# Kernel optimization log

Hardware: AMD Instinct MI355X
Metric: run time of the kernel (lower is better)

Reference implementation:

```python
import math
import jax
import jax.numpy as jnp
from jax import lax

D_MODEL = 1024
BATCH = 16
SEQ = 4096
DEPTH = 2

MEM_LEN = 256
N_EVEN = (DEPTH + 1) // 2
N_ODD = DEPTH // 2
NORM_EPS = 1e-6

RW_HEAD_DIM = 64
RW_DIM = D_MODEL // 2
RW_HEADS = RW_DIM // RW_HEAD_DIM
RW_DECAY_RANK = 64
RW_A_RANK = 64
RW_GATE_RANK = 128
RW_GN_EPS = 64e-5
RW_PROJ = 3 * RW_DIM + RW_DECAY_RANK + RW_A_RANK + RW_GATE_RANK

SSD_HEAD_DIM = 64
SSD_DIM = D_MODEL // 2
SSD_HEADS = SSD_DIM // SSD_HEAD_DIM
SSD_GROUPS = 2
SSD_STATE = 128
SSD_CONV = 3
SSD_CHUNK = 128
SSD_CONV_DIM = SSD_DIM + 2 * SSD_GROUPS * SSD_STATE
SSD_PROJ = SSD_DIM + SSD_CONV_DIM + SSD_HEADS

AB_PROJ = RW_PROJ + SSD_PROJ
AB_OUT = RW_DIM + SSD_DIM

HG_HEADS = 8
HG_KEY_DIM = 128
HG_VAL_DIM = D_MODEL // HG_HEADS
HG_KEY_WIDTH = HG_HEADS * HG_KEY_DIM
HG_VAL_WIDTH = HG_HEADS * HG_VAL_DIM
HG_CHUNK = 64
HG_PROJ = 3 * HG_KEY_WIDTH + 2 * HG_VAL_WIDTH

XA_HEADS = 4
XA_HEAD_DIM = D_MODEL // XA_HEADS
FFN_DIM = ((8 * D_MODEL + 3 * 256 - 1) // (3 * 256)) * 256


def rms_norm(x, gain):
    xf = x.astype(jnp.float32)
    y = xf * lax.rsqrt(jnp.mean(xf * xf, axis=-1, keepdims=True) + NORM_EPS)
    return (y * gain.astype(jnp.float32)).astype(x.dtype)


def flip_time(z):
    return jnp.flip(z, axis=1)


def centred_shift(z):
    prev = jnp.pad(z[:, :-1], ((0, 0), (1, 0), (0, 0)))
    nxt = jnp.pad(z[:, 1:], ((0, 0), (0, 1), (0, 0)))
    return 0.5 * (prev + nxt)


def centred_depthwise_conv(u, w, b):
    out = lax.conv_general_dilated(
        u, w[:, None, :].astype(u.dtype), window_strides=(1,),
        padding=[(SSD_CONV // 2, SSD_CONV // 2)],
        dimension_numbers=('NWC', 'WIO', 'NWC'), feature_group_count=u.shape[-1])
    return out + b.astype(u.dtype)


def rwkv7_scan(r, w, k, v, kk, a):
    nb, _, nh, n = r.shape

    def step(state, inp):
        r_t, w_t, k_t, v_t, kk_t, a_t = inp
        sa = jnp.einsum('bhvk,bhk->bhv', state, -kk_t)
        state = (state * w_t[:, :, None, :]
                 + sa[..., None] * (kk_t * a_t)[:, :, None, :]
                 + v_t[..., None] * k_t[:, :, None, :])
        return state, jnp.einsum('bhvk,bhk->bhv', state, r_t)

    xs = tuple(jnp.moveaxis(z, 1, 0) for z in (r, w, k, v, kk, a))
    _, out = lax.scan(step, jnp.zeros((nb, nh, n, n), jnp.float32), xs)
    return jnp.moveaxis(out, 0, 1)


def rwkv7_branch(p, w0, w2, a0, a2, g2, k_k, k_a, r_k, gn_w, gn_b):
    nb, t, _ = p.shape
    o1, o2, o3 = RW_DIM, 2 * RW_DIM, 3 * RW_DIM
    o4 = o3 + RW_DECAY_RANK
    o5 = o4 + RW_A_RANK
    r, k, v = p[..., :o1], p[..., o1:o2], p[..., o2:o3]
    wd, ad, gd = p[..., o3:o4], p[..., o4:o5], p[..., o5:]

    def heads(z):
        return z.reshape(nb, t, RW_HEADS, RW_HEAD_DIM)

    a = jax.nn.sigmoid(a0 + ad @ a2)
    g = jax.nn.sigmoid(gd) @ g2
    kk = heads(k * k_k)
    kk = kk / jnp.maximum(jnp.linalg.norm(kk, axis=-1, keepdims=True), 1e-12)
    k = k * (1.0 + (a - 1.0) * k_a)
    w_lora = jnp.tanh(wd)

    def decay(d):
        w = -jax.nn.softplus(-(w0[d] + w_lora @ w2[d])) - 0.5
        return heads(jnp.exp(-jnp.exp(w)))

    rh, kh, vh, ah = heads(r), heads(k), heads(v), heads(a)
    o_fwd = rwkv7_scan(rh, decay(0), kh, vh, kk, ah)
    o_bwd = flip_time(rwkv7_scan(flip_time(rh), flip_time(decay(1)), flip_time(kh),
                                 flip_time(vh), flip_time(kk), flip_time(ah)))
    o = o_fwd + o_bwd
    mu = jnp.mean(o, axis=-1, keepdims=True)
    var = jnp.mean(jnp.square(o - mu), axis=-1, keepdims=True)
    o = (o - mu) * lax.rsqrt(var + RW_GN_EPS)
    o = o * gn_w.reshape(RW_HEADS, RW_HEAD_DIM) + gn_b.reshape(RW_HEADS, RW_HEAD_DIM)
    o = o + jnp.sum(rh * kh * r_k, axis=-1, keepdims=True) * vh
    return o.reshape(nb, t, RW_DIM) * g


def ssd_chunked(xs, dt, a, bm, cm):
    nb, t = xs.shape[0], xs.shape[1]
    nc, L = t // SSD_CHUNK, SSD_CHUNK
    J = SSD_HEADS // SSD_GROUPS
    xdt = (xs * dt[..., None]).reshape(nb, nc, L, SSD_GROUPS, J, SSD_HEAD_DIM)
    la = (dt * a).reshape(nb, nc, L, SSD_GROUPS, J).transpose(0, 3, 4, 1, 2)
    bc = bm.reshape(nb, nc, L, SSD_GROUPS, SSD_STATE)
    cc = cm.reshape(nb, nc, L, SSD_GROUPS, SSD_STATE)
    cum = jnp.cumsum(la, axis=-1)
    tri = jnp.tril(jnp.ones((L, L), bool))
    decay = jnp.exp(jnp.where(tri, cum[..., :, None] - cum[..., None, :], -jnp.inf))
    scores = jnp.einsum('bclgn,bcsgn->bgcls', cc, bc)
    y_diag = jnp.einsum('bgjcls,bcsgjp->bclgjp', scores[:, :, None] * decay, xdt)
    states = jnp.einsum('bclgn,bgjcl,bclgjp->bcgjpn', bc, jnp.exp(cum[..., -1:] - cum), xdt)
    tot = jnp.pad(cum[..., -1], ((0, 0), (0, 0), (0, 0), (1, 0)))
    ctot = jnp.cumsum(tot, axis=-1)
    tri_c = jnp.tril(jnp.ones((nc + 1, nc + 1), bool))
    decay_c = jnp.exp(jnp.where(tri_c, ctot[..., :, None] - ctot[..., None, :], -jnp.inf))
    states = jnp.concatenate([jnp.zeros_like(states[:, :1]), states], axis=1)
    carried = jnp.einsum('bgjzc,bcgjpn->bzgjpn', decay_c, states)[:, :-1]
    y_off = jnp.einsum('bclgn,bcgjpn,bgjcl->bclgjp', cc, carried, jnp.exp(cum))
    return (y_diag + y_off).reshape(nb, t, SSD_HEADS, SSD_HEAD_DIM)


def ssd_branch(p, conv_w, conv_b, dt_bias, a_log, d_skip, norm_w):
    nb, t, _ = p.shape
    gn = SSD_GROUPS * SSD_STATE
    z = p[..., :SSD_DIM].astype(jnp.float32)
    xbc = p[..., SSD_DIM:SSD_DIM + SSD_CONV_DIM]
    dt_raw = p[..., SSD_DIM + SSD_CONV_DIM:].astype(jnp.float32)
    xbc = jax.nn.silu(centred_depthwise_conv(xbc, conv_w, conv_b)).astype(jnp.float32)
    xs = xbc[..., :SSD_DIM].reshape(nb, t, SSD_HEADS, SSD_HEAD_DIM)
    bm = xbc[..., SSD_DIM:SSD_DIM + gn].reshape(nb, t, SSD_GROUPS, SSD_STATE)
    cm = xbc[..., SSD_DIM + gn:].reshape(nb, t, SSD_GROUPS, SSD_STATE)
    dt_f = jax.nn.softplus(dt_raw + dt_bias[0])
    dt_b = jax.nn.softplus(dt_raw + dt_bias[1])
    y_f = ssd_chunked(xs, dt_f, -jnp.exp(a_log[0]), bm, cm)
    y_b = flip_time(ssd_chunked(flip_time(xs), flip_time(dt_b), -jnp.exp(a_log[1]),
                                flip_time(bm), flip_time(cm)))
    y = y_f + y_b + d_skip[:, None] * xs
    y = (y.reshape(nb, t, SSD_DIM) * jax.nn.silu(z)).reshape(nb, t, SSD_GROUPS, SSD_DIM // SSD_GROUPS)
    y = y * lax.rsqrt(jnp.mean(y * y, axis=-1, keepdims=True) + NORM_EPS)
    return y.reshape(nb, t, SSD_DIM) * norm_w


def rwkv_ssd_mixer(h, w_in, w_out, rw_mu, rw_w0, rw_w2, rw_a0, rw_a2, rw_g2, rw_k_k, rw_k_a,
                   rw_r_k, rw_gn_w, rw_gn_b, ssd_conv_w, ssd_conv_b, ssd_dt_bias, ssd_a_log,
                   ssd_d, ssd_norm_w):
    p = h @ w_in
    p_rw = p[..., :RW_PROJ].astype(jnp.float32)
    p_rw = p_rw + rw_mu * (centred_shift(p_rw) - p_rw)
    o_rw = rwkv7_branch(p_rw, rw_w0, rw_w2, rw_a0, rw_a2, rw_g2, rw_k_k, rw_k_a, rw_r_k,
                        rw_gn_w, rw_gn_b)
    o_ssd = ssd_branch(p[..., RW_PROJ:], ssd_conv_w, ssd_conv_b, ssd_dt_bias, ssd_a_log,
                       ssd_d, ssd_norm_w)
    o = jnp.concatenate([o_rw, o_ssd], axis=-1).astype(h.dtype)
    return o @ w_out


def gla_chunked(q, k, v, log_f):
    nb, t, nh, dk = q.shape
    dv = v.shape[-1]
    nc, L = t // HG_CHUNK, HG_CHUNK

    def to_chunks(z):
        return z.reshape(nb, nc, L, nh, z.shape[-1]).transpose(1, 0, 3, 2, 4)

    tri = jnp.tril(jnp.ones((L, L), bool))[..., None]

    def step(state, inp):
        qc, kc, vc, gc = inp
        bcum = jnp.cumsum(gc, axis=2)
        decay = jnp.exp(jnp.where(tri, bcum[:, :, :, None, :] - bcum[:, :, None, :, :], -jnp.inf))
        attn = jnp.einsum('bhld,bhlsd,bhsd->bhls', qc, decay, kc)
        out = (jnp.einsum('bhls,bhsv->bhlv', attn, vc)
               + jnp.einsum('bhld,bhdv->bhlv', qc * jnp.exp(bcum), state))
        last = bcum[:, :, -1:, :]
        state = (state * jnp.exp(bcum[:, :, -1, :])[..., None]
                 + jnp.einsum('bhsd,bhsv->bhdv', kc * jnp.exp(last - bcum), vc))
        return state, out

    xs = (to_chunks(q), to_chunks(k), to_chunks(v), to_chunks(log_f))
    _, out = lax.scan(step, jnp.zeros((nb, nh, dk, dv), jnp.float32), xs)
    return out.transpose(1, 0, 3, 2, 4).reshape(nb, t, nh, dv)


def hgrn2_mixer(h, w_in, w_out, norm_w, lb):
    nb, t, _ = h.shape
    kw, vw = HG_KEY_WIDTH, HG_VAL_WIDTH
    p = (h @ w_in).astype(jnp.float32)
    q, f_fwd, f_bwd = p[..., :kw], p[..., kw:2 * kw], p[..., 2 * kw:3 * kw]
    i, g = p[..., 3 * kw:3 * kw + vw], p[..., 3 * kw + vw:]

    def kheads(z):
        return z.reshape(nb, t, HG_HEADS, HG_KEY_DIM)

    def gates(f_raw):
        f = lb + (1.0 - lb) * jax.nn.sigmoid(f_raw)
        return kheads(1.0 - f), kheads(jnp.log(f))

    k_f, lf_f = gates(f_fwd)
    k_b, lf_b = gates(f_bwd)
    qh = kheads(q)
    ih = i.reshape(nb, t, HG_HEADS, HG_VAL_DIM)
    o = (gla_chunked(qh, k_f, ih, lf_f)
         + flip_time(gla_chunked(flip_time(qh), flip_time(k_b), flip_time(ih), flip_time(lf_b))))
    o = o * lax.rsqrt(jnp.mean(o * o, axis=-1, keepdims=True) + NORM_EPS)
    o = o * norm_w.reshape(HG_HEADS, HG_VAL_DIM)
    o = o.reshape(nb, t, vw) * jax.nn.silu(g)
    return o.astype(h.dtype) @ w_out


def memory_cross_attention(h, m, wq, wkv, wo):
    nb, t, _ = h.shape
    nm = m.shape[1]
# ... rest of the reference not shown
```

## Files before the change

kernel.hip:

```cpp
#include <hip/hip_runtime.h>
#include <hip/hip_cooperative_groups.h>
#include <cstdio>
#include <cstdint>
namespace cg = cooperative_groups;

#ifndef MK_COOP
#define MK_COOP 1
#endif

#define LAS __attribute__((address_space(3)))
typedef unsigned short bf16_t;
typedef short bf16x8 __attribute__((ext_vector_type(8)));
typedef float f32x4 __attribute__((ext_vector_type(4)));
typedef float f32x2 __attribute__((ext_vector_type(2)));
typedef unsigned u32x4 __attribute__((ext_vector_type(4)));
typedef unsigned u32x2 __attribute__((ext_vector_type(2)));

constexpr int NB = 16, SEQ = 4096, T = NB * SEQ, D = 1024;
constexpr int ABPAD = 3584, ABP = 3336;
constexpr int HGP = 5120;
constexpr int FFN = 2816;
constexpr int NPHASE = 23;

constexpr size_t MiB = 1u << 20;
constexpr size_t WS_WAB = 1 * MiB, WS_WABO = 8 * MiB, WS_WHG = 10 * MiB, WS_WHGO = 20 * MiB, WS_WQ = 22 * MiB, WS_WKV = 26 * MiB, WS_WO = 34 * MiB,
                 WS_WF1 = 38 * MiB, WS_WF2 = 60 * MiB, WS_G2T = 71 * MiB, WS_MEMN = 72 * MiB, WS_KMEM = 88 * MiB, WS_VT = 104 * MiB,
                 WS_PS = 120 * MiB, WS_H = 128 * MiB, WS_P = 256 * MiB, WS_PATT = 384 * MiB, WS_OMIX0 = 704 * MiB, WS_OMIX1 = 896 * MiB, WS_END = 1024 * MiB;
constexpr size_t DO_STATES = 0, DO_G = 128 * MiB, DO_SG = 192 * MiB, DO_BONUS = 208 * MiB, DO_TOT = 210 * MiB;

constexpr int LDS_BYTES = 163840;
constexpr int XLDS_OFF = 131072;

__device__ __forceinline__ unsigned f2bf(float f) { unsigned u = __builtin_bit_cast(unsigned, f); return (u + 0x7fffu + ((u >> 16) & 1u)) >> 16; }
__device__ __forceinline__ unsigned pk2(float lo, float hi) { return f2bf(lo) | (f2bf(hi) << 16); }
__device__ __forceinline__ float bf2f(unsigned short b) { return __builtin_bit_cast(float, (unsigned)b << 16); }
__device__ __forceinline__ float bflo(unsigned u) { return __builtin_bit_cast(float, u << 16); }
__device__ __forceinline__ float bfhi(unsigned u) { return __builtin_bit_cast(float, u & 0xffff0000u); }
__device__ __forceinline__ float frcp(float x) { return __builtin_amdgcn_rcpf(x); }
__device__ __forceinline__ float sigmoidf_(float x) { return frcp(1.0f + __expf(-x)); }
__device__ __forceinline__ float siluf_(float x) { return x * frcp(1.0f + __expf(-x)); }
__device__ __forceinline__ float wave_sum(float v) {
#pragma unroll
    for (int o = 1; o < 64; o <<= 1) v += __shfl_xor(v, o);
    return v;
}
template <int CTRL> __device__ __forceinline__ float dppf(float x) { return __builtin_bit_cast(float, __builtin_amdgcn_mov_dpp(__builtin_bit_cast(int, x), CTRL, 0xf, 0xf, true)); }
__device__ __forceinline__ float sum8(float v) { v += dppf<0xB1>(v); v += dppf<0x4E>(v); v += dppf<0x141>(v); return v; }
#define LDS_WAIT() asm volatile("s_waitcnt lgkmcnt(0)" ::: "memory")

namespace pg8 {
constexpr int BM = 256, BK = 64, HALF = 128, HTB = HALF * BK * 2, STAGE_BYTES = 8 * HTB, NXCD = 8, WGM = 8;
__host__ __device__ __forceinline__ int lds_byte(int r, int c) { const int st = (r >> 4) * 2 + (c >> 5), rr = r & 15, cc = c & 31, ob = rr * 64 + cc * 2; return st * 1024 + (ob ^ (((ob >> 9) & 1) << 5)); }
__host__ __device__ __forceinline__ void stage_rc(int b, int& R, int& C) { const int st = b / 1024, sb = b % 1024, swz = sb ^ (((sb >> 9) & 1) << 5); R = (st >> 1) * 16 + swz / 64; C = (st & 1) * 32 + (swz % 64) / 2; }
__host__ __device__ __forceinline__ int perm32(int rho) { const int n = rho >> 4, i = rho & 15; return 8 * (i >> 2) + 4 * n + (i & 3); }

struct Unit { int pm, pn, z; };
struct Gemm {
    const bf16_t* A; const bf16_t* Bt; int lda, ldb, K, nM, nN, nZ, zdiv; long sAo, sAi, sBo, sBi, sCo, sCi;
    __device__ __forceinline__ long offA(const Unit& u) const { return (long)(u.z / zdiv) * sAo + (long)(u.z % zdiv) * sAi + (long)u.pm * BM * lda; }
    __device__ __forceinline__ long offB(const Unit& u) const { return (long)(u.z / zdiv) * sBo + (long)(u.z % zdiv) * sBi + (long)u.pn * BM * ldb; }
    __device__ __forceinline__ long offC(const Unit& u) const { return (long)(u.z / zdiv) * sCo + (long)(u.z % zdiv) * sCi; }
};
__device__ __forceinline__ Gemm make_gemm(const bf16_t* A, const bf16_t* Bt, int M, int N, int K, int lda, int ldb) {
    Gemm g; g.A = A; g.Bt = Bt; g.lda = lda; g.ldb = ldb; g.K = K; g.nM = M / BM; g.nN = N / BM; g.nZ = 1; g.zdiv = 1; g.sAo = g.sAi = g.sBo = g.sBi = g.sCo = g.sCi = 0; return g;
}
struct Order {
    int nM, nN, nwg, total, G, c;
    __device__ __forceinline__ void init(const Gemm& g, int G_, int c_) { nM = g.nM; nN = g.nN; nwg = nM * nN; total = nwg * g.nZ; G = G_; c = c_; }
    __device__ __forceinline__ bool next(int i, Unit& u) const {
        const long L = (long)i * G + c; if (L >= total) return false;
        u.z = (int)(L / nwg); int wgid = (int)(L % nwg);
        { const int q = nwg / NXCD, r = nwg % NXCD, xcd = wgid % NXCD, off = wgid / NXCD; wgid = (xcd < r ? xcd * (q + 1) : r * (q + 1) + (xcd - r) * q) + off; }
        const int nig = WGM * nN, gid = wgid / nig, fm = gid * WGM, gsz = (nM - fm) < WGM ? (nM - fm) : WGM;
        u.pm = fm + ((wgid % nig) % gsz); u.pn = (wgid % nig) / gsz; return true;
    }
};

__device__ __forceinline__ unsigned cvt_pk_bf16(float lo, float hi) { unsigned r; asm volatile("v_cvt_pk_bf16_f32 %0, %1, %2" : "=v"(r) : "v"(lo), "v"(hi)); return r; }

__device__ __forceinline__ void row_scales(const float* PS, int rowbase, int fq, float (&rs)[2][4]) {
#pragma unroll
    for (int ai = 0; ai < 2; ++ai)
#pragma unroll
        for (int m = 0; m < 4; ++m) { const f32x4 p = *(const f32x4*)(PS + (size_t)(rowbase + ai * HALF + m * 16) * 16 + fq * 4);
            float s = (p[0] + p[1]) + (p[2] + p[3]); s += __shfl_xor(s, 16); s += __shfl_xor(s, 32); rs[ai][m] = rsqrtf(s * (1.f / 1024.f) + 1e-6f); }
}
struct EpiBf16 {
    static constexpr bool PERM = true;
    bf16_t* O; int ldc; float scale; const float* PS;
    __device__ __forceinline__ void operator()(const f32x4 (&acc)[2][2][4][2], const Unit& u, long coff, int wr, int wc, int fr, int fq, LAS unsigned char* xl) const {
        const int row0 = u.pm * BM + wr * 64 + fr, col0 = u.pn * BM + wc * 32 + 8 * fq; bf16_t* base = O + coff;
        float rs[2][4];
        if (PS) row_scales(PS, row0, fq, rs);
        else {
#pragma unroll
            for (int ai = 0; ai < 2; ++ai)
#pragma unroll
                for (int m = 0; m < 4; ++m) rs[ai][m] = 1.f; }
#pragma unroll
        for (int ai = 0; ai < 2; ++ai)
#pragma unroll
            for (int m = 0; m < 4; ++m) { bf16_t* rowp = base + (size_t)(row0 + ai * HALF + m * 16) * ldc + col0; const float sc_ = scale * rs[ai][m];
#pragma unroll
                for (int bj = 0; bj < 2; ++bj) { const f32x4 v0 = acc[ai][bj][m][0] * sc_, v1 = acc[ai][bj][m][1] * sc_;
                    u32x4 w; w.x = cvt_pk_bf16(v0[0], v0[1]); w.y = cvt_pk_bf16(v0[2], v0[3]); w.z = cvt_pk_bf16(v1[0], v1[1]); w.w = cvt_pk_bf16(v1[2], v1[3]);
                    *(u32x4*)(rowp + bj * HALF) = w; } }
    }
};
struct EpiResid {
    static constexpr bool PERM = false;
    const float* base; float* out; int ldc;
    __device__ __forceinline__ void operator()(const f32x4 (&acc)[2][2][4][2], const Unit& u, long coff, int wr, int wc, int fr, int fq, LAS unsigned char* xl) const {
        const int col0 = u.pn * BM + wc * 32 + 4 * fq;
#pragma unroll
        for (int ai = 0; ai < 2; ++ai)
#pragma unroll
            for (int m = 0; m < 4; ++m) { const size_t off = (size_t)(u.pm * BM + ai * HALF + wr * 64 + m * 16 + fr) * ldc + col0;
#pragma unroll
                for (int bj = 0; bj < 2; ++bj)
#pragma unroll
                    for (int n = 0; n < 2; ++n) { const f32x4 bs = *(const f32x4*)(base + off + bj * HALF + n * 16); *(f32x4*)(out + off + bj * HALF + n * 16) = bs + acc[ai][bj][m][n]; } }
    }
};
struct EpiResidH {
    static constexpr bool PERM = false;
    const float* base; float* out; bf16_t* HB; float* PS; int ldc;
    __device__ __forceinline__ void operator()(const f32x4 (&acc)[2][2][4][2], const Unit& u, long coff, int wr, int wc, int fr, int fq, LAS unsigned char* xl) const {
        const int col0 = u.pn * BM + wc * 32 + 4 * fq;
#pragma unroll
        for (int ai = 0; ai < 2; ++ai)
#pragma unroll
            for (int m = 0; m < 4; ++m) { const int row = u.pm * BM + ai * HALF + wr * 64 + m * 16 + fr; const size_t off = (size_t)row * ldc + col0; float ss = 0.f;
#pragma unroll
                for (int bj = 0; bj < 2; ++bj)
#pragma unroll
                    for (int n = 0; n < 2; ++n) { const f32x4 bs = *(const f32x4*)(base + off + bj * HALF + n * 16); const f32x4 o = bs + acc[ai][bj][m][n]; *(f32x4*)(out + off + bj * HALF + n * 16) = o;
                        ss += (o[0] * o[0] + o[1] * o[1]) + (o[2] * o[2] + o[3] * o[3]);
                        u32x2 w; w.x = cvt_pk_bf16(o[0], o[1]); w.y = cvt_pk_bf16(o[2], o[3]); *(u32x2*)(HB + off + bj * HALF + n * 16) = w; }
                ss += __shfl_xor(ss, 16); ss += __shfl_xor(ss, 32);
                if (fq == 0) PS[(size_t)row * 16 + u.pn * 4 + wc] = ss; }
    }
};
struct EpiSwiglu {
    static constexpr bool PERM = true;
    bf16_t* O; int ldc; const float* PS;
    __device__ __forceinline__ void operator()(const f32x4 (&acc)[2][2][4][2], const Unit& u, long coff, int wr, int wc, int fr, int fq, LAS unsigned char* xl) const {
        const int row0 = u.pm * BM + wr * 64 + fr, col0 = u.pn * HALF + wc * 32 + 8 * fq;
        float rs[2][4]; row_scales(PS, row0, fq, rs);
#pragma unroll
        for (int ai = 0; ai < 2; ++ai)
#pragma unroll
            for (int m = 0; m < 4; ++m) { bf16_t* rowp = O + (size_t)(row0 + ai * HALF + m * 16) * ldc + col0; float r[8]; const float sc_ = rs[ai][m];
#pragma unroll
                for (int n = 0; n < 2; ++n)
#pragma unroll
                    for (int i = 0; i < 4; ++i) { const float g = acc[ai][0][m][n][i] * sc_, uu = acc[ai][1][m][n][i] * sc_; r[n * 4 + i] = siluf_(g) * uu; }
                u32x4 w; w.x = cvt_pk_bf16(r[0], r[1]); w.y = cvt_pk_bf16(r[2], r[3]); w.z = cvt_pk_bf16(r[4], r[5]); w.w = cvt_pk_bf16(r[6], r[7]);
                *(u32x4*)rowp = w; }
    }
};
struct EpiSoftmax {
    static constexpr bool PERM = true;
    bf16_t* O; int ldc;
    __device__ __forceinline__ void operator()(f32x4 (&acc)[2][2][4][2], const Unit& u, long coff, int wr, int wc, int fr, int fq, LAS unsigned char* xl) const {
        LAS float* XM = (LAS float*)xl; LAS float* XS = (LAS float*)(xl + 4096);
#pragma unroll
        for (int ai = 0; ai < 2; ++ai)
#pragma unroll
            for (int m = 0; m < 4; ++m) { float mx = -3.0e38f;
#pragma unroll
                for (int bj = 0; bj < 2; ++bj)
#pragma unroll
                    for (int n = 0; n < 2; ++n)
#pragma unroll
                        for (int i = 0; i < 4; ++i) mx = fmaxf(mx, acc[ai][bj][m][n][i]);
                mx = fmaxf(mx, __shfl_xor(mx, 16)); mx = fmaxf(mx, __shfl_xor(mx, 32));
                if (fq == 0) XM[(ai * HALF + wr * 64 + m * 16 + fr) * 4 + wc] = mx; }
        LDS_WAIT(); __builtin_amdgcn_s_barrier(); asm volatile("" ::: "memory");
#pragma unroll
        for (int ai = 0; ai < 2; ++ai)
#pragma unroll
            for (int m = 0; m < 4; ++m) { const f32x4 mm = *(const LAS f32x4*)(XM + (ai * HALF + wr * 64 + m * 16 + fr) * 4);
                const float mx = fmaxf(fmaxf(mm[0], mm[1]), fmaxf(mm[2], mm[3])); float s = 0.f;
#pragma unroll
                for (int bj = 0; bj < 2; ++bj)
#pragma unroll
                    for (int n = 0; n < 2; ++n)
#pragma unroll
                        for (int i = 0; i < 4; ++i) { const float e = __expf(acc[ai][bj][m][n][i] - mx); acc[ai][bj][m][n][i] = e; s += e; }
                s += __shfl_xor(s, 16); s += __shfl_xor(s, 32);
                if (fq == 0) XS[(ai * HALF + wr * 64 + m * 16 + fr) * 4 + wc] = s; }
        LDS_WAIT(); __builtin_amdgcn_s_barrier(); asm volatile("" ::: "memory");
        const int row0 = u.pm * BM + wr * 64 + fr, col0 = wc * 32 + 8 * fq; bf16_t* base = O + coff;
#pragma unroll
        for (int ai = 0; ai < 2; ++ai)
#pragma unroll
            for (int m = 0; m < 4; ++m) { const f32x4 ss = *(const LAS f32x4*)(XS + (ai * HALF + wr * 64 + m * 16 + fr) * 4);
                const float inv = frcp((ss[0] + ss[1]) + (ss[2] + ss[3])); bf16_t* rowp = base + (size_t)(row0 + ai * HALF + m * 16) * ldc + col0;
#pragma unroll
                for (int bj = 0; bj < 2; ++bj) { const f32x4 v0 = acc[ai][bj][m][0] * inv, v1 = acc[ai][bj][m][1] * inv;
                    u32x4 w; w.x = cvt_pk_bf16(v0[0], v0[1]); w.y = cvt_pk_bf16(v0[2], v0[3]); w.z = cvt_pk_bf16(v1[0], v1[1]); w.w = cvt_pk_bf16(v1[2], v1[3]);
                    *(u32x4*)(rowp + bj * HALF) = w; } }
    }
};

template <class Epi, bool ALIGN_EPI>
__device__ __forceinline__ void gemm_phase(LAS unsigned char* lds, LAS unsigned char* xl, const Gemm g, const Order& S, Epi& E) {
    const int tid = threadIdx.x, wid = __builtin_amdgcn_readfirstlane(tid >> 6), lane = tid & 63, wr = wid >> 2, wc = wid & 3, fr = lane & 15, fq = lane >> 4;
    const int K = g.K, nt = K / BK;
    unsigned voffA[2], voffB[2];
#pragma unroll
    for (int i = 0; i < 2; ++i) { int R, C; stage_rc(tid * 16 + i * 8192, R, C); const int Rb = Epi::PERM ? ((R & ~31) + perm32(R & 31)) : R;
        voffA[i] = (unsigned)(R * g.lda + C) * 2u; voffB[i] = (unsigned)(Rb * g.ldb + C) * 2u; }
    const size_t kstep = (size_t)(BK * 2);
    const size_t hstepA = (size_t)HALF * g.lda * 2, hstepB = (size_t)HALF * g.ldb * 2;
    const unsigned ldsw = (unsigned)wid * 1024u;
    const int aoff = lds_byte(wr * 64 + fr, fq * 8), boff = lds_byte(wc * 32 + fr, fq * 8);
#define PG8_SA(b, h) (((b) * 2 + (h)) * HTB)
#define PG8_SB(b, h) ((4 + (b) * 2 + (h)) * HTB)
#define PG8_STAGE(bufoff, gbase, voff) do { _Pragma("unroll") for (int _i = 0; _i < 2; ++_i) \
        __builtin_amdgcn_global_load_lds((const unsigned*)((const char*)(gbase) + (voff)[_i]), (LAS unsigned*)(lds + (bufoff) + ldsw + _i * 8192), 16, 0, 0); } while (0)
#define PG8_LDA(dst, b, h) do { _Pragma("unroll") for (int m = 0; m < 4; ++m) _Pragma("unroll") for (int k = 0; k < 2; ++k) dst[m][k] = *(const LAS bf16x8*)(lds + PG8_SA(b, h) + aoff + m * 2048 + k * 1024); } while (0)
#define PG8_LDB(dst, b, h) do { _Pragma("unroll") for (int n = 0; n < 2; ++n) _Pragma("unroll") for (int k = 0; k < 2; ++k) dst[n][k] = *(const LAS bf16x8*)(lds + PG8_SB(b, h) + boff + n * 2048 + k * 1024); } while (0)
#define PG8_MMA(ai, bj, At, Bt) do { __builtin_amdgcn_s_setprio(1); _Pragma("unroll") for (int m = 0; m < 4; ++m) _Pragma("unroll") for (int n = 0; n < 2; ++n) _Pragma("unroll") for (int k = 0; k < 2; ++k) \
        acc[ai][bj][m][n] = __builtin_amdgcn_mfma_f32_16x16x32_bf16(Bt[n][k], At[m][k], acc[ai][bj][m][n], 0, 0, 0); __builtin_amdgcn_s_setprio(0); } while (0)
#define PG8_WAIT_V(n) asm volatile("s_waitcnt vmcnt(" #n ")" ::: "memory")
#define PG8_WAIT_L(n) asm volatile("s_waitcnt lgkmcnt(" #n ")" ::: "memory")
#define PG8_BAR __builtin_amdgcn_s_barrier()
#define PG8_SCHED __builtin_amdgcn_sched_barrier(0)
    Unit cur, nxt; int ui = 0;
    if (!S.next(0, cur)) return;
    f32x4 acc[2][2][4][2];
#pragma unroll
    for (int a = 0; a < 2; ++a)
#pragma unroll
        for (int b = 0; b < 2; ++b)
#pragma unroll
            for (int m = 0; m < 4; ++m)
#pragma unroll
                for (int n = 0; n < 2; ++n) acc[a][b][m][n] = (f32x4){0.f, 0.f, 0.f, 0.f};
    bf16x8 At[4][2], B0[2][2], B1[2][2];
    const char* cA = (const char*)g.A + 2 * g.offA(cur); const char* cB = (const char*)g.Bt + 2 * g.offB(cur);
    PG8_STAGE(PG8_SB(0, 0), cB, voffB); PG8_STAGE(PG8_SB(0, 1), cB + hstepB, voffB); PG8_STAGE(PG8_SA(0, 0), cA, voffA); PG8_STAGE(PG8_SA(0, 1), cA + hstepA, voffA);
    if (wr == 1) PG8_BAR;
    PG8_WAIT_V(2); PG8_BAR;
    PG8_STAGE(PG8_SB(1, 0), cB + kstep, voffB); PG8_STAGE(PG8_SA(1, 0), cA + kstep, voffA); PG8_STAGE(PG8_SB(1, 1), cB + hstepB + kstep, voffB);
    PG8_WAIT_V(6); PG8_BAR;
    for (;;) {
        const bool has_next = S.next(ui + 1, nxt);
        const char* nA = has_next ? (const char*)g.A + 2 * g.offA(nxt) : cA; const char* nB = has_next ? (const char*)g.Bt + 2 * g.offB(nxt) : cB;
        for (int t = 0; t < nt; t += 2) {
            const bool last = (t == nt - 2);
            const char* a1 = cA + (size_t)(t + 1) * kstep;
            const char* a2 = last ? nA : cA + (size_t)(t + 2) * kstep; const char* b2 = last ? nB : cB + (size_t)(t + 2) * kstep;
            const char* a3 = a2 + kstep; const char* b3 = b2 + kstep;
            PG8_LDB(B0, 0, 0); PG8_LDB(B1, 0, 1); PG8_SCHED; PG8_LDA(At, 0, 0); PG8_STAGE(PG8_SA(1, 1), a1 + hstepA, voffA);
            PG8_WAIT_V(8); PG8_WAIT_L(0); PG8_BAR; PG8_MMA(0, 0, At, B0); PG8_MMA(0, 1, At, B1); PG8_BAR; PG8_SCHED;
            PG8_LDA(At, 0, 1); PG8_STAGE(PG8_SB(0, 0), b2, voffB); PG8_STAGE(PG8_SB(0, 1), b2 + hstepB, voffB); PG8_STAGE(PG8_SA(0, 0), a2, voffA);
            PG8_WAIT_V(8); PG8_WAIT_L(0); PG8_BAR; PG8_MMA(1, 0, At, B0); PG8_MMA(1, 1, At, B1); PG8_BAR; PG8_SCHED;
            PG8_LDB(B0, 1, 0); PG8_LDB(B1, 1, 1); PG8_SCHED; PG8_LDA(At, 1, 0); PG8_STAGE(PG8_SA(0, 1), a2 + hstepA, voffA);
            PG8_WAIT_V(8); PG8_WAIT_L(0); PG8_BAR; PG8_MMA(0, 0, At, B0); PG8_MMA(0, 1, At, B1); PG8_BAR; PG8_SCHED;
            PG8_LDA(At, 1, 1); PG8_STAGE(PG8_SB(1, 0), b3, voffB); PG8_STAGE(PG8_SB(1, 1), b3 + hstepB, voffB); PG8_STAGE(PG8_SA(1, 0), a3, voffA);
            PG8_WAIT_V(8); PG8_WAIT_L(0); PG8_BAR; PG8_MMA(1, 0, At, B0); PG8_MMA(1, 1, At, B1); PG8_BAR; PG8_SCHED;
        }
        if constexpr (ALIGN_EPI) { if (wr == 0) PG8_BAR; }
        E(acc, cur, g.offC(cur), wr, wc, fr, fq, xl);
        if (!has_next) break;
#pragma unroll
        for (int a = 0; a < 2; ++a)
#pragma unroll
            for (int b = 0; b < 2; ++b)
#pragma unroll
                for (int m = 0; m < 4; ++m)
#pragma unroll
                    for (int n = 0; n < 2; ++n) acc[a][b][m][n] = (f32x4){0.f, 0.f, 0.f, 0.f};
        cur = nxt; cA = nA; cB = nB; ++ui;
        if constexpr (ALIGN_EPI) { if (wr == 1) PG8_BAR; }
    }
    PG8_WAIT_V(0);
    if constexpr (!ALIGN_EPI) { if (wr == 0) PG8_BAR; }
    PG8_BAR;
#undef PG8_SA
#undef PG8_SB
#undef PG8_STAGE
#undef PG8_LDA
#undef PG8_LDB
#undef PG8_MMA
#undef PG8_WAIT_V
#undef PG8_WAIT_L
// ... 538 lines not shown
__device__ __forceinline__ unsigned xb_xcc_id() { return (unsigned)__builtin_amdgcn_s_getreg((3 << 11) | 20) & 0xFu; }
#define XB_SPIN(cond, bar) do { unsigned _sp = 0; while (cond) { __builtin_amdgcn_s_sleep(1); \
    if ((++_sp & 255u) == 0u) { if (xb_ld(&(bar)[XB_TMO])) break; if (_sp > XB_SPIN_CAP) { atomicAdd(&(bar)[XB_TMO], 1u); break; } } } } while (0)

struct XcdBarrier {
    unsigned* bar; unsigned x;
    volatile LAS unsigned* st;
};

__device__ __forceinline__ XcdBarrier xcd_barrier_post(unsigned* bar, volatile LAS unsigned* st) {
    XcdBarrier b; b.bar = bar; b.x = xb_xcc_id(); b.st = st;
    if (threadIdx.x == 0) (void)xb_add(&bar[XB_XCNT(b.x)], 1u);
    return b;
}
__device__ __forceinline__ void xcd_barrier_complete(unsigned* bar, unsigned x, unsigned& nloc, unsigned& nx) {
    const unsigned G = gridDim.x * gridDim.y * gridDim.z;
    unsigned sum, cnt, mine, sp = 0u;
    for (;;) {
        sum = 0u; cnt = 0u; mine = 0u;
#pragma unroll
        for (unsigned j = 0; j < 16; ++j) { const unsigned c = xb_ld(&bar[XB_XCNT(j)]); sum += c; cnt += (c > 0u) ? 1u : 0u; mine = (j == x) ? c : mine; }
        if (sum == G) break;
        __builtin_amdgcn_s_sleep(1);
        if ((++sp & 255u) == 0u) { if (xb_ld(&bar[XB_TMO])) break; if (sp > XB_SPIN_CAP) { atomicAdd(&bar[XB_TMO], 1u); break; } }
    }
    nloc = mine > 0u ? mine : 1u; nx = cnt > 0u ? cnt : 1u;
}

__device__ __forceinline__ void xcd_barrier(const XcdBarrier& b) {
    asm volatile("s_waitcnt vmcnt(0)" ::: "memory");
    __syncthreads();
    if (threadIdx.x == 0) {
        unsigned* bar = b.bar;
        __builtin_amdgcn_s_waitcnt(0);
        unsigned nloc = b.st[0], nx = b.st[1];
        if (nloc == 0u) { xcd_barrier_complete(bar, b.x, nloc, nx); b.st[0] = nloc; b.st[1] = nx; }
        const unsigned old = xb_add(&bar[XB_XSUB(b.x)], 1u);
        const unsigned gen = old / nloc;
        if (old + 1u == (gen + 1u) * nloc) {
            __builtin_amdgcn_fence(__ATOMIC_RELEASE, "agent");
            asm volatile("s_waitcnt vmcnt(0)" ::: "memory");
            const unsigned og = xb_add(&bar[XB_TOP], 1u);
            const unsigned tg = og / nx;
            if (og + 1u == (tg + 1u) * nx) xb_add(&bar[XB_TOPGEN], 1u);
            else XB_SPIN(xb_ld(&bar[XB_TOPGEN]) == tg, bar);
            __builtin_amdgcn_fence(__ATOMIC_ACQUIRE, "agent");
            xb_add(&bar[XB_XGEN(b.x)], 1u);
            asm volatile("s_waitcnt vmcnt(0)" ::: "memory");
        } else {
            XB_SPIN(xb_ld(&bar[XB_XGEN(b.x)]) == gen, bar);
            __builtin_amdgcn_fence(__ATOMIC_ACQUIRE, "agent");
            asm volatile("s_waitcnt vmcnt(0)" ::: "memory");
        }
    }
    __syncthreads();
}


struct Args { const float* in[35]; float* out; unsigned char* ws; int ph_lo, ph_hi; };
static_assert(sizeof(Args) == 304, "Args layout");

__global__ void __launch_bounds__(512, 2) mk_fwd(Args args) {
    extern __shared__ __attribute__((aligned(16))) unsigned char lds_raw[];
    LAS unsigned char* lds = (LAS unsigned char*)lds_raw; LAS unsigned char* xl = lds + XLDS_OFF;
    const int G = gridDim.x, bx = blockIdx.x, NGW = G * 8;
#define LOCAL_IDS int tid = threadIdx.x; asm volatile("" : "+v"(tid)); const int lane = tid & 63, wave = __builtin_amdgcn_readfirstlane(tid >> 6), gw = bx * 8 + wave; (void)lane; (void)gw;
    typedef const __attribute__((address_space(4))) unsigned char* kaptr_t;
    kaptr_t ka = (kaptr_t)__builtin_amdgcn_kernarg_segment_ptr();
#define INP(k) (*(const float* const volatile __attribute__((address_space(4)))*)(ka + 8 * (k)))
    unsigned char* ws = *(unsigned char* const volatile __attribute__((address_space(4)))*)(ka + 288); float* out = *(float* const volatile __attribute__((address_space(4)))*)(ka + 280);
    const float* x = INP(0);
    bf16_t* WAB = (bf16_t*)(ws + WS_WAB); bf16_t* WABO = (bf16_t*)(ws + WS_WABO); bf16_t* WHG = (bf16_t*)(ws + WS_WHG); bf16_t* WHGO = (bf16_t*)(ws + WS_WHGO);
    bf16_t* WQ = (bf16_t*)(ws + WS_WQ); bf16_t* WKV = (bf16_t*)(ws + WS_WKV); bf16_t* WO = (bf16_t*)(ws + WS_WO); bf16_t* WF1 = (bf16_t*)(ws + WS_WF1); bf16_t* WF2 = (bf16_t*)(ws + WS_WF2);
    bf16_t* G2T = (bf16_t*)(ws + WS_G2T); bf16_t* MEMN = (bf16_t*)(ws + WS_MEMN); bf16_t* KMEM = (bf16_t*)(ws + WS_KMEM); bf16_t* VT = (bf16_t*)(ws + WS_VT);
    bf16_t* H = (bf16_t*)(ws + WS_H); bf16_t* P = (bf16_t*)(ws + WS_P); bf16_t* PATT = (bf16_t*)(ws + WS_PATT); bf16_t* OMIX0 = (bf16_t*)(ws + WS_OMIX0); bf16_t* OMIX1 = (bf16_t*)(ws + WS_OMIX1); float* PSB = (float*)(ws + WS_PS);
#define COMMA ,
    bf16_t* STATES = (bf16_t*)((unsigned char*)out + DO_STATES); bf16_t* GG = (bf16_t*)((unsigned char*)out + DO_G); bf16_t* SG = (bf16_t*)((unsigned char*)out + DO_SG);
    float* BONUS = (float*)((unsigned char*)out + DO_BONUS); float* TOT = (float*)((unsigned char*)out + DO_TOT);
    cg::grid_group grid = cg::this_grid();
    { volatile LAS unsigned* st_ = (volatile LAS unsigned*)(lds + LDS_BYTES - 16); if (threadIdx.x < 4) st_[threadIdx.x] = 0u; }
    __syncthreads();
    const XcdBarrier xbar = xcd_barrier_post((unsigned*)ws, (volatile LAS unsigned*)(lds + LDS_BYTES - 16));
    const int lo = *(const int volatile __attribute__((address_space(4)))*)(ka + 296), hi = *(const int volatile __attribute__((address_space(4)))*)(ka + 300);
#ifndef PH_EN
#define PH_EN(k) 1
#endif
#define IN(k) (PH_EN(k) && lo <= (k) && (k) < hi)
#ifndef DUP_MASK
#define DUP_MASK 0ull
#endif
#define REPS(k) (1 + (int)(((unsigned long long)(DUP_MASK) >> (k)) & 1ull))
#define PHASE(k) for (int rep_ = 0; rep_ < (IN(k) ? REPS(k) : 0); ++rep_, ((REPS(k) > 1) ? (grid.sync(), 0) : 0))
#define SEAM(k) do { if (IN(k) && IN((k) + 1)) { if ((k) == 0) grid.sync(); else xcd_barrier(xbar); } } while (0)
#define RUN_GEMM(EPI, ALIGN, gd, ep) do { pg8::Order S_; S_.init(gd, G, bx); pg8::gemm_phase<EPI, ALIGN>(lds, xl, gd, S_, ep); } while (0)

    PHASE(0) { LOCAL_IDS
        LAS float* scr = (LAS float*)(lds + wave * 16384);
        constexpr int I_AB = 16 * 112, I_SQ = 16 * 32, I_HG = 16 * 160, I_KV = 16 * 64, I_F1 = 16 * 176, I_F2 = 44 * 32, I_G2 = 2 * 16;
        constexpr int NIT = I_AB + I_SQ + I_HG + I_SQ + 2 * I_SQ + 2 * I_KV + 2 * I_SQ + 2 * I_F1 + 2 * I_F2 + I_G2;
        for (int it = gw; it < NIT; it += NGW) {
            int r = it;
            if (r < I_AB) { transpose_item<0>(INP(3), 1024, ABP, WAB, scr, r, 112, lane); continue; } r -= I_AB;
            if (r < I_SQ) { transpose_item<0>(INP(4), 1024, 1024, WABO, scr, r, 32, lane); continue; } r -= I_SQ;
            if (r < I_HG) { transpose_item<0>(INP(22), 1024, HGP, WHG, scr, r, 160, lane, INP(2) + D); continue; } r -= I_HG;
            if (r < I_SQ) { transpose_item<0>(INP(23), 1024, 1024, WHGO, scr, r, 32, lane); continue; } r -= I_SQ;
            if (r < 2 * I_SQ) { const int l = r / I_SQ; transpose_item<0>(INP(28) + (size_t)l * D * D, 1024, 1024, WQ + (size_t)l * D * D, scr, r % I_SQ, 32, lane, INP(26) + l * D); continue; } r -= 2 * I_SQ;
            if (r < 2 * I_KV) { const int l = r / I_KV; transpose_item<0>(INP(29) + (size_t)l * D * 2048, 1024, 2048, WKV + (size_t)l * D * 2048, scr, r % I_KV, 64, lane); continue; } r -= 2 * I_KV;
            if (r < 2 * I_SQ) { const int l = r / I_SQ; transpose_item<0>(INP(30) + (size_t)l * D * D, 1024, 1024, WO + (size_t)l * D * D, scr, r % I_SQ, 32, lane); continue; } r -= 2 * I_SQ;
            if (r < 2 * I_F1) { const int l = r / I_F1; transpose_item<1>(INP(32) + (size_t)l * D * 2 * FFN, 1024, 2 * FFN, WF1 + (size_t)l * D * 2 * FFN, scr, r % I_F1, 176, lane, INP(31) + l * D); continue; } r -= 2 * I_F1;
            if (r < 2 * I_F2) { const int l = r / I_F2; transpose_item<0>(INP(33) + (size_t)l * FFN * D, FFN, 1024, WF2 + (size_t)l * FFN * D, scr, r % I_F2, 32, lane); continue; } r -= 2 * I_F2;
            transpose_item<0>(INP(10), 128, 512, G2T, scr, r, 16, lane);
        }
        rms_rows_phase(x, INP(2), H, T, gw, NGW, lane);
        for (int m = gw; m < 2 * 4096; m += NGW) { const int l = m >> 12, r = m & 4095; rms_row_bf16(INP(1) + (size_t)r * D, INP(27) + l * D, MEMN + (size_t)m * D, lane); }
        __syncthreads();
    }
    SEAM(0);
    PHASE(1) {
        { pg8::Gemm g = pg8::make_gemm(H, WAB, T, ABPAD, 1024, 1024, 1024); pg8::EpiBf16 E{P, ABPAD, 1.0f, nullptr}; RUN_GEMM(pg8::EpiBf16, true, g, E); }
        { pg8::Gemm g = pg8::make_gemm(MEMN, WKV, 4096, 1024, 1024, 1024, 1024); g.nZ = 2; g.sAo = 4096L * D; g.sBo = 2048L * D; g.sCo = 4096L * D; pg8::EpiBf16 E{KMEM, 1024, 1.0f, nullptr}; RUN_GEMM(pg8::EpiBf16, true, g, E); }
        { pg8::Gemm g = pg8::make_gemm(WKV + (size_t)1024 * D, MEMN, 1024, 4096, 1024, 1024, 1024); g.nZ = 2; g.sAo = 2048L * D; g.sBo = 4096L * D; g.sCo = 4096L * D; pg8::EpiBf16 E{VT, 4096, 1.0f, nullptr}; RUN_GEMM(pg8::EpiBf16, true, g, E); }
    }
    SEAM(1);
    PHASE(2) {
#ifndef DUP_RWKV
#define DUP_RWKV 0
#endif
#ifndef DUP_S1
#define DUP_S1 0
#endif
        for (int r2 = 0; r2 <= DUP_RWKV; ++r2)
        for (int cid = bx; cid < 256; cid += G)
            rwkv_chain(lds, cid, P, INP(5), INP(6), INP(7), INP(8), INP(9), INP(11), INP(12), INP(13), H, SG, BONUS);
        for (int r2 = 0; r2 <= DUP_S1; ++r2)
        for (int u = bx; u < 1024; u += G) ssd_s1_unit(lds, u, P, INP(16), INP(17), INP(18), INP(19), STATES, TOT);
        __syncthreads();
    }
    SEAM(2);
    PHASE(3) {
        { int k128 = 128; asm volatile("" : "+s"(k128)); pg8::Gemm g = pg8::make_gemm(SG, G2T, T, 512, k128, 128, 128); pg8::EpiBf16 E{GG, 512, 1.0f, nullptr}; RUN_GEMM(pg8::EpiBf16, true, g, E); }
        { LOCAL_IDS ssd_s2(STATES, OMIX1, TOT, bx * 512 + tid, G * 512); }
    }
    SEAM(3);
    PHASE(4) {
#ifndef DUP_S3
#define DUP_S3 0
#endif
        for (int r2 = 0; r2 <= DUP_S3; ++r2)
        for (int u = bx; u < 1024; u += G) ssd_s3_unit(lds, u, P, INP(16), INP(17), INP(18), INP(19), INP(20), INP(21), OMIX1, OMIX0);
        __syncthreads();
        { LOCAL_IDS rwkv_combine(P, H, BONUS, GG, INP(5), INP(14), INP(15), OMIX0, gw, NGW, lane); }
    }
    SEAM(4);
    PHASE(5) { pg8::Gemm g = pg8::make_gemm(OMIX0, WABO, T, 1024, 1024, 1024, 1024); pg8::EpiResidH E{x, out, H, PSB, 1024}; RUN_GEMM(pg8::EpiResidH, true, g, E); }
    SEAM(5);

#define ATTN_FFN(base, L, LASTEPI) \
    PHASE(base) { pg8::Gemm g = pg8::make_gemm(H, WQ + (size_t)(L) * D * D, T, 1024, 1024, 1024, 1024); pg8::EpiBf16 E{P, 1024, 0.0625f, PSB}; RUN_GEMM(pg8::EpiBf16, true, g, E); } \
    SEAM(base); \
    PHASE(base + 1) { pg8::Gemm g = pg8::make_gemm(P, KMEM + (size_t)(L) * 4096 * D, SEQ, 256, 256, 1024, 1024); g.nZ = 64; g.zdiv = 4; \
        g.sAo = (long)SEQ * D; g.sAi = 256; g.sBo = 256L * D; g.sBi = 256; g.sCo = (long)SEQ * D; g.sCi = 256; pg8::EpiSoftmax E{PATT, 1024}; RUN_GEMM(pg8::EpiSoftmax, true, g, E); } \
    SEAM(base + 1); \
    PHASE(base + 2) { pg8::Gemm g = pg8::make_gemm(PATT, VT + (size_t)(L) * 4096 * D, SEQ, 256, 256, 1024, 4096); g.nZ = 64; g.zdiv = 4; \
        g.sAo = (long)SEQ * D; g.sAi = 256; g.sBo = 256; g.sBi = 256L * 4096; g.sCo = (long)SEQ * D; g.sCi = 256; pg8::EpiBf16 E{P, 1024, 1.0f, nullptr}; RUN_GEMM(pg8::EpiBf16, true, g, E); } \
    SEAM(base + 2); \
    PHASE(base + 3) { pg8::Gemm g = pg8::make_gemm(P, WO + (size_t)(L) * D * D, T, 1024, 1024, 1024, 1024); pg8::EpiResidH E{out, out, H, PSB, 1024}; RUN_GEMM(pg8::EpiResidH, true, g, E); } \
    SEAM(base + 3); \
    PHASE(base + 4) { pg8::Gemm g = pg8::make_gemm(H, WF1 + (size_t)(L) * D * 2 * FFN, T, 2 * FFN, 1024, 1024, 1024); pg8::EpiSwiglu E{P, FFN, PSB}; RUN_GEMM(pg8::EpiSwiglu, true, g, E); } \
    SEAM(base + 4); \
    PHASE(base + 5) { pg8::Gemm g = pg8::make_gemm(P, WF2 + (size_t)(L) * FFN * D, T, 1024, FFN, FFN, FFN); LASTEPI } \
    SEAM(base + 5);

    ATTN_FFN(6, 0, pg8::EpiResidH E{out COMMA out COMMA H COMMA PSB COMMA 1024}; RUN_GEMM(pg8::EpiResidH, true, g, E);)

    PHASE(12) { pg8::Gemm g = pg8::make_gemm(H, WHG, T, HGP, 1024, 1024, 1024); pg8::EpiBf16 E{P, HGP, 1.0f, PSB}; RUN_GEMM(pg8::EpiBf16, true, g, E); }
    SEAM(12);
    PHASE(13) {
#ifdef DUP_HGRN
        for (int cid = bx; cid < 256; cid += G) hgrn_chain(lds, cid, P, INP(25), OMIX1, 1024, 0, 0);
        grid.sync();
#endif
        for (int cid = bx; cid < 256; cid += G) hgrn_chain(lds, cid, P, INP(25), P, HGP, 1024, 1024); }
    SEAM(13);
    PHASE(14) { LOCAL_IDS hgrn_combine(P, INP(24), OMIX1, gw, NGW, lane); }
    SEAM(14);
    PHASE(15) { pg8::Gemm g = pg8::make_gemm(OMIX1, WHGO, T, 1024, 1024, 1024, 1024); pg8::EpiResidH E{out, out, H, PSB, 1024}; RUN_GEMM(pg8::EpiResidH, true, g, E); }
    SEAM(15);

    ATTN_FFN(16, 1, pg8::EpiResid E{out COMMA out COMMA 1024}; RUN_GEMM(pg8::EpiResid, true, g, E);)

    PHASE(22) { LOCAL_IDS
        const float* fg = INP(34);
        for (int m = gw; m < T; m += NGW) { f32x4* xr = (f32x4*)(out + (size_t)m * D) + lane; f32x4 v[4]; float s = 0.f;
#pragma unroll
            for (int j = 0; j < 4; ++j) { v[j] = xr[64 * j]; s += (v[j].x * v[j].x + v[j].y * v[j].y) + (v[j].z * v[j].z + v[j].w * v[j].w); }
            const float rs = rsqrtf(wave_sum(s) * (1.f / D) + 1e-6f);
#pragma unroll
            for (int j = 0; j < 4; ++j) { const f32x4 g = ((const f32x4*)fg)[lane + 64 * j]; f32x4 o = v[j] * rs * g;
                xr[64 * j] = o; } }
    }
#undef IN
#undef SEAM
#undef RUN_GEMM
}

extern "C" void kernel_launch(void* const* d_in, const int* in_sizes, int n_in, void* d_out, int out_size, void* d_ws, size_t ws_size, hipStream_t stream) {
    static int grid = 0;
    if (grid == 0) {
        if (n_in != 35 || out_size != T * D || ws_size < WS_END) { fprintf(stderr, "kernel_launch: unexpected shapes (n_in %d out %d ws %zu)\n", n_in, out_size, ws_size); grid = -1; return; }
        int dev = 0, cus = 0, per_cu = 0;
        hipGetDevice(&dev); hipDeviceGetAttribute(&cus, hipDeviceAttributeMultiprocessorCount, dev);
        hipFuncSetAttribute((const void*)mk_fwd, hipFuncAttributeMaxDynamicSharedMemorySize, LDS_BYTES);
        hipOccupancyMaxActiveBlocksPerMultiprocessor(&per_cu, (const void*)mk_fwd, 512, LDS_BYTES);
        if (per_cu < 1) { fprintf(stderr, "kernel_launch: occupancy query says %d blocks per CU\n", per_cu); per_cu = 1; }
        (void)hipGetLastError();
        grid = cus * 1;
    }
    if (grid < 0) return;
    if (hipMemsetAsync(d_ws, 0, 65536, stream) != hipSuccess) { fprintf(stderr, "kernel_launch: memset of the barrier words failed\n"); return; }
    Args a{};
    for (int i = 0; i < 35; ++i) a.in[i] = (const float*)d_in[i];
    a.out = (float*)d_out; a.ws = (unsigned char*)d_ws;
#if MK_COOP
    a.ph_lo = 0; a.ph_hi = NPHASE;
    void* kargs[] = {&a};
    hipError_t e = hipLaunchCooperativeKernel((const void*)mk_fwd, dim3(grid), dim3(512), kargs, LDS_BYTES, stream);
    if (e != hipSuccess) fprintf(stderr, "cooperative launch failed: %s (grid %d)\n", hipGetErrorString(e), grid);
#else
    for (int ph = 0; ph < NPHASE; ++ph) { a.ph_lo = ph; a.ph_hi = ph + 1; hipLaunchKernelGGL(mk_fwd, dim3(grid), dim3(512), LDS_BYTES, stream, a); }
#endif
}
```

Measured before the change: 7.306 ms.

## Carry residual stream in bf16 instead of fp32 across residual epilogues

Residual GEMM epilogues no longer read and write an fp32 residual buffer. The running residual is kept only as the bf16 copy H, and each epilogue reads H, adds the GEMM result and writes H back. The final RMSNorm reuses the row sum-of-squares partials from the last epilogue and reads bf16 H instead of re-reading fp32 out. The bf16 conversion helper also moves from inline asm to a compiler vector convert. This roughly halves residual-stream traffic per residual GEMM and removes a full fp32 pass at the end, but it rounds the residual to bf16 at every layer, which costs accuracy.

```diff
diff --git a/kernel.hip b/kernel.hip
--- a/kernel.hip
+++ b/kernel.hip
@@ -31,8 +31,9 @@
 constexpr int LDS_BYTES = 163840;
 constexpr int XLDS_OFF = 131072;
 
-__device__ __forceinline__ unsigned f2bf(float f) { unsigned u = __builtin_bit_cast(unsigned, f); return (u + 0x7fffu + ((u >> 16) & 1u)) >> 16; }
-__device__ __forceinline__ unsigned pk2(float lo, float hi) { return f2bf(lo) | (f2bf(hi) << 16); }
+typedef __bf16 bf16x2_t __attribute__((ext_vector_type(2)));
+__device__ __forceinline__ unsigned pk2(float lo, float hi) { const f32x2 v = {lo, hi}; return __builtin_bit_cast(unsigned, __builtin_convertvector(v, bf16x2_t)); }
+__device__ __forceinline__ unsigned f2bf(float f) { return pk2(f, 0.f) & 0xffffu; }
 __device__ __forceinline__ float bf2f(unsigned short b) { return __builtin_bit_cast(float, (unsigned)b << 16); }
 __device__ __forceinline__ float bflo(unsigned u) { return __builtin_bit_cast(float, u << 16); }
 __device__ __forceinline__ float bfhi(unsigned u) { return __builtin_bit_cast(float, u & 0xffff0000u); }
@@ -76,7 +77,7 @@
     }
 };
 
-__device__ __forceinline__ unsigned cvt_pk_bf16(float lo, float hi) { unsigned r; asm volatile("v_cvt_pk_bf16_f32 %0, %1, %2" : "=v"(r) : "v"(lo), "v"(hi)); return r; }
+__device__ __forceinline__ unsigned cvt_pk_bf16(float lo, float hi) { return pk2(lo, hi); }
 
 __device__ __forceinline__ void row_scales(const float* PS, int rowbase, int fq, float (&rs)[2][4]) {
 #pragma unroll
@@ -135,6 +136,28 @@
                 for (int bj = 0; bj < 2; ++bj)
 #pragma unroll
                     for (int n = 0; n < 2; ++n) { const f32x4 bs = *(const f32x4*)(base + off + bj * HALF + n * 16); const f32x4 o = bs + acc[ai][bj][m][n]; *(f32x4*)(out + off + bj * HALF + n * 16) = o;
+                        ss += (o[0] * o[0] + o[1] * o[1]) + (o[2] * o[2] + o[3] * o[3]);
+                        u32x2 w; w.x = cvt_pk_bf16(o[0], o[1]); w.y = cvt_pk_bf16(o[2], o[3]); *(u32x2*)(HB + off + bj * HALF + n * 16) = w; }
+                ss += __shfl_xor(ss, 16); ss += __shfl_xor(ss, 32);
+                if (fq == 0) PS[(size_t)row * 16 + u.pn * 4 + wc] = ss; }
+    }
+};
+struct EpiResidB {
+    static constexpr bool PERM = false;
+    const float* basef; bf16_t* HB; float* PS; int ldc;
+    __device__ __forceinline__ void operator()(const f32x4 (&acc)[2][2][4][2], const Unit& u, long coff, int wr, int wc, int fr, int fq, LAS unsigned char* xl) const {
+        const int col0 = u.pn * BM + wc * 32 + 4 * fq;
+#pragma unroll
+        for (int ai = 0; ai < 2; ++ai)
+#pragma unroll
+            for (int m = 0; m < 4; ++m) { const int row = u.pm * BM + ai * HALF + wr * 64 + m * 16 + fr; const size_t off = (size_t)row * ldc + col0; float ss = 0.f;
+#pragma unroll
+                for (int bj = 0; bj < 2; ++bj)
+#pragma unroll
+                    for (int n = 0; n < 2; ++n) { f32x4 bs;
+                        if (basef) bs = *(const f32x4*)(basef + off + bj * HALF + n * 16);
+                        else { const u32x2 hb = *(const u32x2*)(HB + off + bj * HALF + n * 16); bs = (f32x4){bflo(hb.x), bfhi(hb.x), bflo(hb.y), bfhi(hb.y)}; }
+                        const f32x4 o = bs + acc[ai][bj][m][n];
                         ss += (o[0] * o[0] + o[1] * o[1]) + (o[2] * o[2] + o[3] * o[3]);
                         u32x2 w; w.x = cvt_pk_bf16(o[0], o[1]); w.y = cvt_pk_bf16(o[2], o[3]); *(u32x2*)(HB + off + bj * HALF + n * 16) = w; }
                 ss += __shfl_xor(ss, 16); ss += __shfl_xor(ss, 32);
@@ -979,7 +1002,7 @@
         { LOCAL_IDS rwkv_combine(P, H, BONUS, GG, INP(5), INP(14), INP(15), OMIX0, gw, NGW, lane); }
     }
     SEAM(4);
-    PHASE(5) { pg8::Gemm g = pg8::make_gemm(OMIX0, WABO, T, 1024, 1024, 1024, 1024); pg8::EpiResidH E{x, out, H, PSB, 1024}; RUN_GEMM(pg8::EpiResidH, true, g, E); }
+    PHASE(5) { pg8::Gemm g = pg8::make_gemm(OMIX0, WABO, T, 1024, 1024, 1024, 1024); pg8::EpiResidB E{x, H, PSB, 1024}; RUN_GEMM(pg8::EpiResidB, true, g, E); }
     SEAM(5);
 
 #define ATTN_FFN(base, L, LASTEPI) \
@@ -991,14 +1014,14 @@
     PHASE(base + 2) { pg8::Gemm g = pg8::make_gemm(PATT, VT + (size_t)(L) * 4096 * D, SEQ, 256, 256, 1024, 4096); g.nZ = 64; g.zdiv = 4; \
         g.sAo = (long)SEQ * D; g.sAi = 256; g.sBo = 256; g.sBi = 256L * 4096; g.sCo = (long)SEQ * D; g.sCi = 256; pg8::EpiBf16 E{P, 1024, 1.0f, nullptr}; RUN_GEMM(pg8::EpiBf16, true, g, E); } \
     SEAM(base + 2); \
-    PHASE(base + 3) { pg8::Gemm g = pg8::make_gemm(P, WO + (size_t)(L) * D * D, T, 1024, 1024, 1024, 1024); pg8::EpiResidH E{out, out, H, PSB, 1024}; RUN_GEMM(pg8::EpiResidH, true, g, E); } \
+    PHASE(base + 3) { pg8::Gemm g = pg8::make_gemm(P, WO + (size_t)(L) * D * D, T, 1024, 1024, 1024, 1024); pg8::EpiResidB E{nullptr, H, PSB, 1024}; RUN_GEMM(pg8::EpiResidB, true, g, E); } \
     SEAM(base + 3); \
     PHASE(base + 4) { pg8::Gemm g = pg8::make_gemm(H, WF1 + (size_t)(L) * D * 2 * FFN, T, 2 * FFN, 1024, 1024, 1024); pg8::EpiSwiglu E{P, FFN, PSB}; RUN_GEMM(pg8::EpiSwiglu, true, g, E); } \
     SEAM(base + 4); \
     PHASE(base + 5) { pg8::Gemm g = pg8::make_gemm(P, WF2 + (size_t)(L) * FFN * D, T, 1024, FFN, FFN, FFN); LASTEPI } \
     SEAM(base + 5);
 
-    ATTN_FFN(6, 0, pg8::EpiResidH E{out COMMA out COMMA H COMMA PSB COMMA 1024}; RUN_GEMM(pg8::EpiResidH, true, g, E);)
+    ATTN_FFN(6, 0, pg8::EpiResidB E{nullptr COMMA H COMMA PSB COMMA 1024}; RUN_GEMM(pg8::EpiResidB, true, g, E);)
 
     PHASE(12) { pg8::Gemm g = pg8::make_gemm(H, WHG, T, HGP, 1024, 1024, 1024); pg8::EpiBf16 E{P, HGP, 1.0f, PSB}; RUN_GEMM(pg8::EpiBf16, true, g, E); }
     SEAM(12);
@@ -1011,20 +1034,21 @@
     SEAM(13);
     PHASE(14) { LOCAL_IDS hgrn_combine(P, INP(24), OMIX1, gw, NGW, lane); }
     SEAM(14);
-    PHASE(15) { pg8::Gemm g = pg8::make_gemm(OMIX1, WHGO, T, 1024, 1024, 1024, 1024); pg8::EpiResidH E{out, out, H, PSB, 1024}; RUN_GEMM(pg8::EpiResidH, true, g, E); }
+    PHASE(15) { pg8::Gemm g = pg8::make_gemm(OMIX1, WHGO, T, 1024, 1024, 1024, 1024); pg8::EpiResidB E{nullptr, H, PSB, 1024}; RUN_GEMM(pg8::EpiResidB, true, g, E); }
     SEAM(15);
 
-    ATTN_FFN(16, 1, pg8::EpiResid E{out COMMA out COMMA 1024}; RUN_GEMM(pg8::EpiResid, true, g, E);)
+    ATTN_FFN(16, 1, pg8::EpiResidB E{nullptr COMMA H COMMA PSB COMMA 1024}; RUN_GEMM(pg8::EpiResidB, true, g, E);)
 
     PHASE(22) { LOCAL_IDS
         const float* fg = INP(34);
-        for (int m = gw; m < T; m += NGW) { f32x4* xr = (f32x4*)(out + (size_t)m * D) + lane; f32x4 v[4]; float s = 0.f;
-#pragma unroll
-            for (int j = 0; j < 4; ++j) { v[j] = xr[64 * j]; s += (v[j].x * v[j].x + v[j].y * v[j].y) + (v[j].z * v[j].z + v[j].w * v[j].w); }
-            const float rs = rsqrtf(wave_sum(s) * (1.f / D) + 1e-6f);
-#pragma unroll
-            for (int j = 0; j < 4; ++j) { const f32x4 g = ((const f32x4*)fg)[lane + 64 * j]; f32x4 o = v[j] * rs * g;
-                xr[64 * j] = o; } }
+        for (int m = gw; m < T; m += NGW) {
+            const f32x4 pa = *(const f32x4*)(PSB + (size_t)m * 16 + (lane & 3) * 4); float sq = (pa[0] + pa[1]) + (pa[2] + pa[3]); sq += __shfl_xor(sq, 1); sq += __shfl_xor(sq, 2);
+            const float rs = rsqrtf(sq * (1.f / D) + 1e-6f);
+            const bf16_t* hr = H + (size_t)m * D; float* orow = out + (size_t)m * D;
+#pragma unroll
+            for (int j = 0; j < 2; ++j) { const int c = (lane + 64 * j) * 8; const u32x4 hv = *(const u32x4*)(hr + c); const f32x4 g0 = *(const f32x4*)(fg + c), g1 = *(const f32x4*)(fg + c + 4);
+                *(f32x4*)(orow + c) = (f32x4){bflo(hv.x) * rs * g0[0], bfhi(hv.x) * rs * g0[1], bflo(hv.y) * rs * g0[2], bfhi(hv.y) * rs * g0[3]};
+                *(f32x4*)(orow + c + 4) = (f32x4){bflo(hv.z) * rs * g1[0], bfhi(hv.z) * rs * g1[1], bflo(hv.w) * rs * g1[2], bfhi(hv.w) * rs * g1[3]}; } }
     }
 #undef IN
 #undef SEAM
```

Result: faster. 6.769 ms (-7.4%).
